# Kernel optimization log

Measured on AMD Instinct MI355X. Metric: run time of the kernel, lower is better.

The kernel has to match this reference:

```python
import jax, jax.numpy as jnp
from jax import lax
import numpy as np

D_MODEL = 2048
BATCH = 8
SEQ = 2048
DEPTH = 2

GRID_W = 64
CTX_LEN = 256
N_MOD = 9
D_FF = 5632
LN_EPS = 1e-5
DEEPNORM_ALPHA = (2 * DEPTH) ** 0.25
DEEPNORM_BETA = (8 * DEPTH) ** -0.25
FFN_RES = 0.5

A_HEADS = 8
A_KV_HEADS = 2
A_GROUP = A_HEADS // A_KV_HEADS
A_HEAD_DIM = 128
A_Q_DIM = A_HEADS * A_HEAD_DIM
A_KV_DIM = A_KV_HEADS * A_HEAD_DIM
WINDOW = 128
A_BLOCK = 128
N_SIDE = -(-WINDOW // A_BLOCK)
ROPE_BASE = 10000.0
MASK_VALUE = -1e30

R_HEAD_DIM = 64
R_DIM = D_MODEL // 2
R_HEADS = R_DIM // R_HEAD_DIM
DECAY_LORA = 96
ICLR_LORA = 96
GATE_LORA = 256
CONV_W = 3
R_GN_EPS = 64e-5

G_HEADS = 4
G_KEY_DIM = D_MODEL // 2
G_VAL_DIM = D_MODEL
G_DK = G_KEY_DIM // G_HEADS
G_DV = G_VAL_DIM // G_HEADS
G_GATE_RANK = 16
G_GATE_NORM = 16.0
G_CHUNK = 64
G_EPS = 1e-5

ATT_SPLIT = (A_Q_DIM, A_KV_DIM, A_KV_DIM)
RWKV_SPLIT = (R_DIM, R_DIM, R_DIM, 2 * DECAY_LORA, 2 * ICLR_LORA, GATE_LORA)
GLA_SPLIT = (G_KEY_DIM, G_KEY_DIM, G_VAL_DIM, G_VAL_DIM, 2 * G_GATE_RANK)
GATE_SPLIT = (D_MODEL, D_MODEL, D_MODEL)
ATT_COLS = sum(ATT_SPLIT)
RWKV_COLS = sum(RWKV_SPLIT)
GLA_COLS = sum(GLA_SPLIT)
GATE_COLS = sum(GATE_SPLIT)
GROUP_SPLIT = (ATT_COLS, RWKV_COLS, GLA_COLS, GATE_COLS)
IN_COLS = sum(GROUP_SPLIT)


def _split(z, sizes):
    idx = [int(i) for i in np.cumsum(sizes)[:-1]]
    return jnp.split(z, idx, axis=-1)


def _heads(t, n_heads):
    return t.reshape(*t.shape[:-1], n_heads, t.shape[-1] // n_heads)


def _layer_norm(x):
    xf = x.astype(jnp.float32)
    mu = jnp.mean(xf, -1, keepdims=True)
    var = jnp.mean(jnp.square(xf - mu), -1, keepdims=True)
    return ((xf - mu) * lax.rsqrt(var + LN_EPS)).astype(x.dtype)


def _post_norm(x_res, y, g, b):
    return _layer_norm(DEEPNORM_ALPHA * x_res + y) * g + b


def _modulate(x, shift, scale):
    return _layer_norm(x) * (1 + scale) + shift


def _swiglu(h, w_gu, w_down):
    gate, up = jnp.split(h @ w_gu, 2, axis=-1)
    return (jax.nn.silu(gate) * up) @ w_down


def _ffn_sublayer(x, shift, scale, gate, w_gu, w_down, g, b):
    y = _swiglu(_modulate(x, shift, scale), w_gu, w_down)
    return _post_norm(x, FFN_RES * gate * y, g, b)


def _axial_rope(n, dtype):
    rows = n // GRID_W
    row = jnp.repeat(jnp.arange(rows, dtype=jnp.float32), GRID_W)
    col = jnp.tile(jnp.arange(GRID_W, dtype=jnp.float32), rows)
    n_freq = A_HEAD_DIM // 4
    inv_freq = ROPE_BASE ** (-jnp.arange(n_freq, dtype=jnp.float32) / n_freq)
    ang = jnp.stack([row, col], -1)[:, :, None] * inv_freq
    return jnp.cos(ang)[:, None].astype(dtype), jnp.sin(ang)[:, None].astype(dtype)


def _apply_rope(x, cos, sin):
    xr = x.reshape(*x.shape[:-1], 2, 2, A_HEAD_DIM // 4)
    x1, x2 = xr[..., 0, :], xr[..., 1, :]
    out = jnp.stack([x1 * cos - x2 * sin, x2 * cos + x1 * sin], axis=-2)
    return out.reshape(x.shape)


def _window_attention_latent(q, q_plain, k, v, k_ctx, v_ctx, sink):
    B, S = q.shape[:2]
    C = k_ctx.shape[1]
    nb = S // A_BLOCK
    n_band = 2 * N_SIDE + 1
    band = n_band * A_BLOCK
    scale = A_HEAD_DIM ** -0.5
    qb = q.reshape(B, nb, A_BLOCK, A_KV_HEADS, A_GROUP, A_HEAD_DIM)
    qpb = q_plain.reshape(B, nb, A_BLOCK, A_KV_HEADS, A_GROUP, A_HEAD_DIM)
    pad = ((0, 0), (N_SIDE * A_BLOCK, N_SIDE * A_BLOCK), (0, 0), (0, 0))
    kp = jnp.pad(k, pad).reshape(B, nb + 2 * N_SIDE, A_BLOCK, A_KV_HEADS, A_HEAD_DIM)
    vp = jnp.pad(v, pad).reshape(B, nb + 2 * N_SIDE, A_BLOCK, A_KV_HEADS, A_HEAD_DIM)
    kband = jnp.concatenate([kp[:, j:j + nb] for j in range(n_band)], axis=2)
    vband = jnp.concatenate([vp[:, j:j + nb] for j in range(n_band)], axis=2)
    s_loc = jnp.einsum('bnqhgd,bnkhd->bnhgqk', qb, kband).astype(jnp.float32) * scale
    blk = jnp.arange(nb)[:, None, None]
    qpos = blk * A_BLOCK + jnp.arange(A_BLOCK)[None, :, None]
    kpos = (blk - N_SIDE) * A_BLOCK + jnp.arange(band)[None, None, :]
    valid = (jnp.abs(qpos - kpos) <= WINDOW) & (kpos >= 0) & (kpos < S)
    s_loc = jnp.where(valid[None, :, None, None], s_loc, MASK_VALUE)
    s_ctx = jnp.einsum('bnqhgd,bchd->bnhgqc', qpb, k_ctx).astype(jnp.float32) * scale
    s_sink = jnp.broadcast_to(sink.reshape(A_KV_HEADS, A_GROUP, 1, 1).astype(jnp.float32),
                              s_loc.shape[:-1] + (1,))
    p = jax.nn.softmax(jnp.concatenate([s_loc, s_ctx, s_sink], axis=-1), axis=-1)
    p_loc = p[..., :band].astype(v.dtype)
    p_ctx = p[..., band:band + C].astype(v.dtype)
    o = (jnp.einsum('bnhgqk,bnkhd->bnqhgd', p_loc, vband)
         + jnp.einsum('bnhgqc,bchd->bnqhgd', p_ctx, v_ctx))
    return o.reshape(B, S, A_Q_DIM)


def _context_attention(q, k, v, sink):
    B, C = q.shape[:2]
    qg = q.reshape(B, C, A_KV_HEADS, A_GROUP, A_HEAD_DIM)
    s = jnp.einsum('bqhgd,bkhd->bhgqk', qg, k).astype(jnp.float32) * (A_HEAD_DIM ** -0.5)
    s_sink = jnp.broadcast_to(sink.reshape(A_KV_HEADS, A_GROUP, 1, 1).astype(jnp.float32),
                              s.shape[:-1] + (1,))
    p = jax.nn.softmax(jnp.concatenate([s, s_sink], axis=-1), axis=-1)
    o = jnp.einsum('bhgqk,bkhd->bqhgd', p[..., :C].astype(v.dtype), v)
    return o.reshape(B, C, A_Q_DIM)


def _centred_dwconv(z, w):
    L = z.shape[1]
    pad = CONV_W // 2
    zp = jnp.pad(z, ((0, 0), (pad, pad), (0, 0)))
    out = zp[:, 0:L] * w[0]
    for i in range(1, CONV_W):
        out = out + zp[:, i:i + L] * w[i]
    return out


def _rwkv_inputs(z, p):
    z = _centred_dwconv(z, p['rwkv_conv'])
    r, k, v, wc, ac, gc = _split(z, RWKV_SPLIT)
    wc = jnp.split(wc, 2, axis=-1)
    ac = jnp.split(ac, 2, axis=-1)
    g = jax.nn.sigmoid(gc) @ p['rwkv_g2']
    kk = _heads((k * p['rwkv_k_k']).astype(jnp.float32), R_HEADS)
    kk = kk / jnp.maximum(jnp.linalg.norm(kk, axis=-1, keepdims=True), 1e-12)
    dirs = []
    for d in range(2):
        w = -jax.nn.softplus(-(p['rwkv_w0'][d] + jnp.tanh(wc[d]) @ p['rwkv_w2'][d])) - 0.5
        decay = jnp.exp(-jnp.exp(w.astype(jnp.float32)))
        a = jax.nn.sigmoid(p['rwkv_a0'][d] + ac[d] @ p['rwkv_a2'][d])
        kd = k * (1 + (a - 1) * p['rwkv_k_a'])
        dirs.append((_heads(decay, R_HEADS), _heads(kd, R_HEADS), _heads(a, R_HEADS)))
    return _heads(r, R_HEADS), _heads(v, R_HEADS), kk, g, dirs


def _rwkv7_scan(r, decay, k, v, kk, a, s0, reverse):
    dt = r.dtype
    xs = tuple(jnp.moveaxis(t.astype(jnp.float32), 1, 0) for t in (r, decay, k, v, kk, a))

    def step(s, inp):
        r_t, w_t, k_t, v_t, kk_t, a_t = inp
        sa = jnp.einsum('bhij,bhj->bhi', s, -kk_t)
        s = (s * w_t[:, :, None, :] + sa[..., None] * (kk_t * a_t)[:, :, None, :]
             + v_t[..., None] * k_t[:, :, None, :])
        return s, jnp.einsum('bhij,bhj->bhi', s, r_t)

    s_fin, ys = lax.scan(step, s0, xs, reverse=reverse)
    return jnp.moveaxis(ys, 0, 1).astype(dt), s_fin


def _rwkv_output(ys, r, v, kds, g, p, dtype):
    o = (ys[0] + ys[1]).astype(jnp.float32)
    mu = jnp.mean(o, -1, keepdims=True)
    var = jnp.mean(jnp.square(o - mu), -1, keepdims=True)
    o = (o - mu) * lax.rsqrt(var + R_GN_EPS)
    o = o * p['rwkv_ln_w'].reshape(R_HEADS, R_HEAD_DIM) + p['rwkv_ln_b'].reshape(R_HEADS, R_HEAD_DIM)
    bonus = sum(jnp.sum(r * kd * p['rwkv_r_k'], axis=-1, keepdims=True) * v for kd in kds)
    B, L = o.shape[:2]
    return ((o + bonus).reshape(B, L, R_DIM) * g).astype(dtype)


def _rwkv_mixer(z_lat, z_ctx, p, with_ctx_out):
    r_c, v_c, kk_c, g_c, dirs_c = _rwkv_inputs(z_ctx, p)
    r_l, v_l, kk_l, g_l, dirs_l = _rwkv_inputs(z_lat, p)
    s0 = jnp.zeros((z_lat.shape[0], R_HEADS, R_HEAD_DIM, R_HEAD_DIM), jnp.float32)
    ys_l, ys_c = [], []
    for d in range(2):
        rev = d == 1
        dec_c, k_c, a_c = dirs_c[d]
        y_c, s_c = _rwkv7_scan(r_c, dec_c, k_c, v_c, kk_c, a_c, s0, rev)
        dec_l, k_l, a_l = dirs_l[d]
        y_l, _ = _rwkv7_scan(r_l, dec_l, k_l, v_l, kk_l, a_l, s_c, rev)
        ys_c.append(y_c)
        ys_l.append(y_l)
    out_l = _rwkv_output(ys_l, r_l, v_l, [dl[1] for dl in dirs_l], g_l, p, z_lat.dtype)
    out_c = _rwkv_output(ys_c, r_c, v_c, [dc[1] for dc in dirs_c], g_c, p, z_ctx.dtype) if with_ctx_out else None
    return out_l, out_c


def _gla_inputs(z, p):
    q, k, v, g, ac = _split(z, GLA_SPLIT)
    ac = jnp.split(ac, 2, axis=-1)
    q = _heads(q, G_HEADS) * (G_DK ** -0.5)
    log_a = [_heads(jax.nn.log_sigmoid((ac[d] @ p['gla_wa2'][d] + p['gla_ba'][d]).astype(jnp.float32))
                    / G_GATE_NORM, G_HEADS) for d in range(2)]
    return q, _heads(k, G_HEADS), _heads(v, G_HEADS), g, log_a


def _gla_chunked(q, k, v, log_a, s0):
    dt = v.dtype
    B, L, H, _ = q.shape
    Dv = v.shape[-1]
    nc = L // G_CHUNK

    def chunks(t):
        return t.reshape(B, nc, G_CHUNK, H, t.shape[-1]).astype(jnp.float32)
# ... rest of the reference not shown
```

## Files before the change

kernel.hip:

```cpp
#include <hip/hip_runtime.h>
#include <cstdio>
#include <cstdint>

#define GAS __attribute__((address_space(1)))
#define LAS __attribute__((address_space(3)))
typedef unsigned short bf16;
typedef unsigned v4u __attribute__((ext_vector_type(4)));
typedef unsigned v2u __attribute__((ext_vector_type(2)));
typedef float f32x4 __attribute__((ext_vector_type(4)));
typedef float f32x2 __attribute__((ext_vector_type(2)));
typedef short bf16x8 __attribute__((ext_vector_type(8)));

__device__ __forceinline__ float bf2f(unsigned short b) { return __builtin_bit_cast(float, ((unsigned)b) << 16); }
__device__ __forceinline__ float bflo(unsigned w) { return __builtin_bit_cast(float, w << 16); }
__device__ __forceinline__ float bfhi(unsigned w) { return __builtin_bit_cast(float, w & 0xffff0000u); }
__device__ __forceinline__ unsigned f2bf(float f) { unsigned u = __builtin_bit_cast(unsigned, f); return (u + 0x7fffu + ((u >> 16) & 1u)) >> 16; }
__device__ __forceinline__ unsigned pk2(float lo, float hi) { return f2bf(lo) | (f2bf(hi) << 16); }
__device__ __forceinline__ float wave_sum(float v) {
#pragma unroll
    for (int o = 1; o < 64; o <<= 1) v += __shfl_xor(v, o);
    return v;
}
__device__ __forceinline__ float fsigmoid(float x) { return 1.0f / (1.0f + __expf(-x)); }
__device__ __forceinline__ float fsilu(float x) { return x / (1.0f + __expf(-x)); }
__device__ __forceinline__ float fsoftplus(float x) { return fmaxf(x, 0.f) + __logf(1.0f + __expf(-fabsf(x))); }
__device__ __forceinline__ float ftanh(float x) { const float e = __expf(-2.0f * fabsf(x)); const float t = (1.0f - e) / (1.0f + e); return x < 0.f ? -t : t; }

namespace pg8 {
#define PG8_LAS __attribute__((address_space(3)))
typedef unsigned short bf16_t;
typedef short bf16x8 __attribute__((ext_vector_type(8)));
typedef float f32x4 __attribute__((ext_vector_type(4)));
typedef unsigned u32x4 __attribute__((ext_vector_type(4)));
constexpr int BM = 256, BK = 64, HALF = 128, HTB = HALF * BK * 2  , STAGE_BYTES = 8 * HTB, NXCD = 8, WGM = 8;

__host__ __device__ __forceinline__ int lds_byte(int r, int c) { const int st = (r >> 4) * 2 + (c >> 5), rr = r & 15, cc = c & 31, ob = rr * 64 + cc * 2; return st * 1024 + (ob ^ (((ob >> 9) & 1) << 5)); }
__host__ __device__ __forceinline__ void stage_rc(int b, int& R, int& C) { const int st = b / 1024, sb = b % 1024, swz = sb ^ (((sb >> 9) & 1) << 5); R = (st >> 1) * 16 + swz / 64; C = (st & 1) * 32 + (swz % 64) / 2; }
__host__ __device__ __forceinline__ int perm32(int rho) { const int n = rho >> 4, i = rho & 15; return 8 * (i >> 2) + 4 * n + (i & 3); }

struct Unit { int pm, pn; };
struct Gemm { const bf16_t* A; const bf16_t* Bt; int M, N, K, lda, ldb; };

struct StaticOrder {
    int nM, nN, nwg, G, c;
    __host__ __device__ void init(int M, int N, int G_, int c_) { nM = M / BM; nN = N / BM; nwg = nM * nN; G = G_; c = c_; }
    __host__ __device__ bool next(int i, Unit& u) const {
        const long L = (long)i * G + c; if (L >= nwg) return false;
        int wgid = (int)L; { const int q = nwg / NXCD, r = nwg % NXCD, xcd = wgid % NXCD, off = wgid / NXCD; wgid = (xcd < r ? xcd * (q + 1) : r * (q + 1) + (xcd - r) * q) + off; }
        const int nig = WGM * nN, gid = wgid / nig, fm = gid * WGM, gsz = (nM - fm) < WGM ? (nM - fm) : WGM;
        u.pm = fm + ((wgid % nig) % gsz); u.pn = (wgid % nig) / gsz; return true;
    }
    __device__ __forceinline__ void a_ready(const Unit&) const {}
    __device__ __forceinline__ void done(const Unit&) const {}
};

__device__ __forceinline__ unsigned cvt_pk_bf16(float lo, float hi) { unsigned r; asm volatile("v_cvt_pk_bf16_f32 %0, %1, %2" : "=v"(r) : "v"(lo), "v"(hi)); return r; }

#define EPI_ROWS_BEGIN \
    _Pragma("unroll") for (int ai = 0; ai < 2; ++ai) _Pragma("unroll") for (int m = 0; m < 4; ++m) { const int row = u.pm * BM + ai * HALF + wr * 64 + m * 16 + fr;
#define EPI_ROWS_END }

template <int ACT, size_t O0, size_t O1, size_t O2, int T1, int T2, int L0, int L1, int L2> struct EpiBf16Seg {
    static constexpr bool PERM = true, AFTER_DRAIN = false;
    unsigned char* ws;
    __device__ __forceinline__ void operator()(const f32x4 (&acc)[2][2][4][2], const Unit& u, int wr, int wc, int fr, int fq) const {
        const size_t off = u.pn >= T2 ? O2 : (u.pn >= T1 ? O1 : O0); const int l = u.pn >= T2 ? L2 : (u.pn >= T1 ? L1 : L0), tb = u.pn >= T2 ? T2 : (u.pn >= T1 ? T1 : 0);
        bf16_t* base = (bf16_t*)(ws + off);
        const int col0 = (u.pn - tb) * BM + wc * 32 + 8 * fq;
        EPI_ROWS_BEGIN
            bf16_t* rowp = base + (size_t)row * l + col0;
#pragma unroll
            for (int bj = 0; bj < 2; ++bj) { f32x4 v0 = acc[ai][bj][m][0], v1 = acc[ai][bj][m][1];
                if (ACT == 1) {
#pragma unroll
                    for (int j = 0; j < 4; ++j) { v0[j] = fsigmoid(v0[j]); v1[j] = fsigmoid(v1[j]); } }
                u32x4 w; w.x = cvt_pk_bf16(v0[0], v0[1]); w.y = cvt_pk_bf16(v0[2], v0[3]); w.z = cvt_pk_bf16(v1[0], v1[1]); w.w = cvt_pk_bf16(v1[2], v1[3]);
                *(u32x4*)(rowp + bj * HALF) = w; }
        EPI_ROWS_END
    }
};
struct EpiSwiglu {
    static constexpr bool PERM = true, AFTER_DRAIN = false;
    bf16_t* H; int ldh;
    __device__ __forceinline__ void operator()(const f32x4 (&acc)[2][2][4][2], const Unit& u, int wr, int wc, int fr, int fq) const {
        const int col0 = u.pn * HALF + wc * 32 + 8 * fq;
        EPI_ROWS_BEGIN
            f32x4 g0 = acc[ai][0][m][0], g1 = acc[ai][0][m][1]; const f32x4 u0 = acc[ai][1][m][0], u1 = acc[ai][1][m][1];
#pragma unroll
            for (int j = 0; j < 4; ++j) { g0[j] = fsilu(g0[j]) * u0[j]; g1[j] = fsilu(g1[j]) * u1[j]; }
            u32x4 w; w.x = cvt_pk_bf16(g0[0], g0[1]); w.y = cvt_pk_bf16(g0[2], g0[3]); w.z = cvt_pk_bf16(g1[0], g1[1]); w.w = cvt_pk_bf16(g1[2], g1[3]);
            *(u32x4*)(H + (size_t)row * ldh + col0) = w;
        EPI_ROWS_END
    }
};
struct EpiResid {
    static constexpr bool PERM = true, AFTER_DRAIN = false;
    float* xl; float* xc; const float* mods; int kmod; float alpha, coef;
    __device__ __forceinline__ void operator()(const f32x4 (&acc)[2][2][4][2], const Unit& u, int wr, int wc, int fr, int fq) const {
        const int bsel = u.pm < 64 ? (u.pm >> 3) : 8;
        const float* mp = mods + (size_t)bsel * (9 * 2048) + kmod * 2048;
        float* xb = u.pm < 64 ? xl : xc - (size_t)16384 * 2048;
        const int col0 = u.pn * BM + wc * 32 + 8 * fq;
        f32x4 mv[2][2];
#pragma unroll
        for (int bj = 0; bj < 2; ++bj)
#pragma unroll
            for (int n = 0; n < 2; ++n) mv[bj][n] = *(const f32x4*)(mp + col0 + bj * HALF + 4 * n) * coef;
        EPI_ROWS_BEGIN
            float* rowp = xb + (size_t)row * 2048 + col0;
#pragma unroll
            for (int bj = 0; bj < 2; ++bj)
#pragma unroll
                for (int n = 0; n < 2; ++n) { f32x4* p = (f32x4*)(rowp + bj * HALF + 4 * n); const f32x4 x = *p; *p = x * alpha + mv[bj][n] * acc[ai][bj][m][n]; }
            asm volatile("" ::: "memory");
        EPI_ROWS_END
    }
};
template <int MODE> struct EpiBranch {
    static constexpr bool PERM = true, AFTER_DRAIN = false;
    const bf16_t* GT; int ldg, goff; float* T; bf16_t* O;
    __device__ __forceinline__ void operator()(const f32x4 (&acc)[2][2][4][2], const Unit& u, int wr, int wc, int fr, int fq) const {
        const int col0 = u.pn * BM + wc * 32 + 8 * fq;
        EPI_ROWS_BEGIN
#pragma unroll
            for (int bj = 0; bj < 2; ++bj) {
                const u32x4 gw = *(const u32x4*)(GT + (size_t)row * ldg + goff + col0 + bj * HALF);
                f32x4 g0 = (f32x4){bflo(gw.x), bfhi(gw.x), bflo(gw.y), bfhi(gw.y)}, g1 = (f32x4){bflo(gw.z), bfhi(gw.z), bflo(gw.w), bfhi(gw.w)};
                f32x4 v0 = g0 * acc[ai][bj][m][0], v1 = g1 * acc[ai][bj][m][1];
                float* tp = T + (size_t)row * 2048 + col0 + bj * HALF;
                if (MODE >= 1) { v0 += *(const f32x4*)tp; v1 += *(const f32x4*)(tp + 4); }
                if (MODE <= 1) { *(f32x4*)tp = v0; *(f32x4*)(tp + 4) = v1; }
                else { u32x4 w; w.x = cvt_pk_bf16(v0[0], v0[1]); w.y = cvt_pk_bf16(v0[2], v0[3]); w.z = cvt_pk_bf16(v1[0], v1[1]); w.w = cvt_pk_bf16(v1[2], v1[3]);
                    *(u32x4*)(O + (size_t)row * 2048 + col0 + bj * HALF) = w; }
            }
            asm volatile("" ::: "memory");
        EPI_ROWS_END
    }
};
template <int MODE> struct EpiLora {
// ... 604 lines not shown
            const unsigned vv0[4] = {rv0.x, rv0.y, rv0.z, rv0.w}, vv1[4] = {rv1.x, rv1.y, rv1.z, rv1.w};
#pragma unroll
            for (int x = 0; x < 4; ++x) {
                ST_(unsigned short, a_pvt + (2 * x) * GT_LD * 2) = (unsigned short)(vv0[x] & 0xffffu);
                ST_(unsigned short, a_pvt + (2 * x + 1) * GT_LD * 2) = (unsigned short)(vv0[x] >> 16);
                ST_(unsigned short, a_pvt + (2 * x) * GT_LD * 2 + 64) = (unsigned short)(vv1[x] & 0xffffu);
                ST_(unsigned short, a_pvt + (2 * x + 1) * GT_LD * 2 + 64) = (unsigned short)(vv1[x] >> 16);
            }
        }
        __syncthreads();
        if (chunk + 1 < 36) GLA_ISSUE(chunk + 1);
#pragma unroll
        for (int tt = 0; tt < 2; ++tt) {
            const int t = 2 * w + tt, jt = t >> 2, it = t & 3;
            f32x4 acc = (f32x4){0.f, 0.f, 0.f, 0.f};
            if (jt <= it) {
                const unsigned ak = a_f8 + G_KI + jt * (16 * GQ_LD * 2), aq = a_f8 + G_QD + it * (16 * GQ_LD * 2);
#pragma unroll
                for (int s = 0; s < 8; ++s) {
                    const bf16x8 a = LD_(bf16x8, ak + 64 * s);
                    const bf16x8 bb = LD_(bf16x8, aq + 64 * s);
                    acc = __builtin_amdgcn_mfma_f32_16x16x32_bf16(a, bb, acc, 0, 0, 0);
                }
            }
            const int i = 16 * it + l16, j0 = 16 * jt + 4 * g;
            const float m0 = (j0 + 0 <= i) ? acc[0] : 0.f, m1 = (j0 + 1 <= i) ? acc[1] : 0.f, m2 = (j0 + 2 <= i) ? acc[2] : 0.f, m3 = (j0 + 3 <= i) ? acc[3] : 0.f;
            ST_(v2u, G_AM + (i * GT_LD + j0) * 2) = (v2u){pg8::cvt_pk_bf16(m0, m1), pg8::cvt_pk_bf16(m2, m3)};
        }
        __syncthreads();
        {
            f32x4 O[4];
#pragma unroll
            for (int mt = 0; mt < 4; ++mt) O[mt] = (f32x4){0.f, 0.f, 0.f, 0.f};
#pragma unroll
            for (int s = 0; s < 8; ++s) {
                const bf16x8 bs = pack8(S[2 * s], S[2 * s + 1]);
#pragma unroll
                for (int mt = 0; mt < 4; ++mt) {
                    const v2u a0 = LD_(v2u, a_f4 + (16 * mt * GQ_LD + 32 * s) * 2);
                    const v2u a1 = LD_(v2u, a_f4 + (16 * mt * GQ_LD + 32 * s + 16) * 2);
                    const bf16x8 a = __builtin_bit_cast(bf16x8, (v4u){a0.x, a0.y, a1.x, a1.y});
                    O[mt] = __builtin_amdgcn_mfma_f32_16x16x32_bf16(a, bs, O[mt], 0, 0, 0);
                }
                asm volatile("" ::: "memory");
            }
            const unsigned avt = a_t8 + G_VT + w * (16 * GT_LD * 2);
            const bf16x8 vb0 = LD_(bf16x8, avt);
            const bf16x8 vb1 = LD_(bf16x8, avt + 64);
#pragma unroll
            for (int mt = 0; mt < 4; ++mt) {
                const bf16x8 a0 = LD_(bf16x8, a_t8 + G_AM + mt * (16 * GT_LD * 2));
                O[mt] = __builtin_amdgcn_mfma_f32_16x16x32_bf16(a0, vb0, O[mt], 0, 0, 0);
                if (mt >= 2) { const bf16x8 a1 = LD_(bf16x8, a_t8 + G_AM + mt * (16 * GT_LD * 2) + 64);
                    O[mt] = __builtin_amdgcn_mfma_f32_16x16x32_bf16(a1, vb1, O[mt], 0, 0, 0); }
            }
            if (!(last && chunk < 4)) {
                bf16* yp = YG + (size_t)(r0 + sgn * 4 * g) * 2048 + h * 512 + dvs * 128 + 16 * w + l16;
                const long sy = (long)sgn * 2048;
#pragma unroll
                for (int mt = 0; mt < 4; ++mt) {
#pragma unroll
                    for (int r = 0; r < 4; ++r) { asm volatile("" : "+v"(yp)); yp[(long)r * sy] = (bf16)f2bf(O[mt][r]); }
                    yp += 16 * sy;
                }
            }
#pragma unroll
            for (int t = 0; t < 16; ++t) {
                const bf16x8 a0 = LD_(bf16x8, a_t8 + G_KT + t * (16 * GT_LD * 2));
                const bf16x8 a1 = LD_(bf16x8, a_t8 + G_KT + t * (16 * GT_LD * 2) + 64);
                S[t] = __builtin_amdgcn_mfma_f32_16x16x32_bf16(a0, vb0, S[t], 0, 0, 0);
                S[t] = __builtin_amdgcn_mfma_f32_16x16x32_bf16(a1, vb1, S[t], 0, 0, 0);
                const f32x4 eb = LD_(f32x4, a_ebl + 64 * t);
                S[t] = S[t] * eb;
                asm volatile("" ::: "memory");
            }
        }
        __syncthreads();
    }
#undef GLA_ISSUE
}
#undef LD_
#undef ST_

__device__ __forceinline__ void ld32bf(const bf16* p, float (&d)[32], float sc) {
#pragma unroll
    for (int i = 0; i < 4; ++i) { const v4u w = ((const v4u*)p)[i];
        d[8 * i + 0] = bflo(w.x) * sc; d[8 * i + 1] = bfhi(w.x) * sc; d[8 * i + 2] = bflo(w.y) * sc; d[8 * i + 3] = bfhi(w.y) * sc;
        d[8 * i + 4] = bflo(w.z) * sc; d[8 * i + 5] = bfhi(w.z) * sc; d[8 * i + 6] = bflo(w.w) * sc; d[8 * i + 7] = bfhi(w.w) * sc; }
}
__device__ __forceinline__ float dot32bf(const bf16* p, const float (&q)[32]) {
    float s0 = 0.f, s1 = 0.f;
#pragma unroll
    for (int i = 0; i < 4; ++i) { const v4u w = ((const v4u*)p)[i];
        s0 += q[8 * i + 0] * bflo(w.x); s1 += q[8 * i + 1] * bfhi(w.x); s0 += q[8 * i + 2] * bflo(w.y); s1 += q[8 * i + 3] * bfhi(w.y);
        s0 += q[8 * i + 4] * bflo(w.z); s1 += q[8 * i + 5] * bfhi(w.z); s0 += q[8 * i + 6] * bflo(w.w); s1 += q[8 * i + 7] * bfhi(w.w); }
    return s0 + s1;
}
__device__ __forceinline__ void attn_key(float s, bool valid, const bf16* vp, float& mx, float& lsum, float (&o)[32]) {
    s = red4(s);
    s = valid ? s : -1e30f;
    const float mn = fmaxf(mx, s);
    const float corr = __expf(mx - mn), p = __expf(s - mn);
    lsum = lsum * corr + p; mx = mn;
    if (__builtin_amdgcn_ballot_w64(corr != 1.0f) != 0ull) {
#pragma unroll
        for (int i = 0; i < 32; ++i) o[i] *= corr; }
#pragma unroll
    for (int i = 0; i < 4; ++i) { const v4u w = ((const v4u*)vp)[i];
        o[8 * i + 0] += p * bflo(w.x); o[8 * i + 1] += p * bfhi(w.x); o[8 * i + 2] += p * bflo(w.y); o[8 * i + 3] += p * bfhi(w.y);
        o[8 * i + 4] += p * bflo(w.z); o[8 * i + 5] += p * bfhi(w.z); o[8 * i + 6] += p * bflo(w.w); o[8 * i + 7] += p * bfhi(w.w); }
}
__device__ __forceinline__ void attn_store(bf16* op, const float (&o)[32], float inv) {
#pragma unroll
    for (int i = 0; i < 4; ++i) { v4u w; w.x = pk2(o[8 * i] * inv, o[8 * i + 1] * inv); w.y = pk2(o[8 * i + 2] * inv, o[8 * i + 3] * inv); w.z = pk2(o[8 * i + 4] * inv, o[8 * i + 5] * inv); w.w = pk2(o[8 * i + 6] * inv, o[8 * i + 7] * inv);
        ((v4u*)op)[i] = w; }
}
__device__ __forceinline__ void attn_item(const Frame& F, ArgsRef A, int l, int item) {
    const int lane = F.lane, qi = lane >> 2, part = lane & 3;
    bf16* ZA = RGN(bf16, R_ZA); const bf16* QR = RGN(bf16, R_QR); const bf16* KR = RGN(bf16, R_KR);
    const float scale = 0.08838834764831845f;
    float o[32];
#pragma unroll
    for (int i = 0; i < 32; ++i) o[i] = 0.f;
    if (item < 8192) {
        const int qb = item & 127, hq = (item >> 7) & 7, b = item >> 10, hk = hq >> 2;
        const int t = qb * 16 + qi, m = b * SEQ + t;
        float mx = A.in[11][l * 8 + hq], lsum = 1.f;
        {
            float qr[32]; ld32bf(QR + (size_t)m * 1024 + hq * 128 + part * 32, qr, scale);
            const int j0 = (qb * 16 - 128) > 0 ? (qb * 16 - 128) : 0, j1 = (qb * 16 + 15 + 128) < (SEQ - 1) ? (qb * 16 + 15 + 128) : (SEQ - 1);
            for (int j = j0; j <= j1; ++j) {
                const float s = dot32bf(KR + (size_t)(b * SEQ + j) * 256 + hk * 128 + part * 32, qr);
                const int dlt = t - j; const bool valid = dlt <= 128 && dlt >= -128;
                attn_key(s, valid, ZA + (size_t)(b * SEQ + j) * ZA_W + 1280 + hk * 128 + part * 32, mx, lsum, o);
            }
        }
        {
            float qp[32]; ld32bf(ZA + (size_t)m * ZA_W + hq * 128 + part * 32, qp, scale);
            for (int c = 0; c < CL; ++c) {
                const bf16* kr = ZA + (size_t)(ML + b * CL + c) * ZA_W + 1024 + hk * 128 + part * 32;
                const float s = dot32bf(kr, qp);
                attn_key(s, true, kr + 256, mx, lsum, o);
            }
        }
        attn_store(ZA + (size_t)m * ZA_W + hq * 128 + part * 32, o, 1.0f / lsum);
    } else {
        const int it = item - 8192; const int qb = it & 15, hq = (it >> 4) & 7, b = it >> 7, hk = hq >> 2;
        const int m = ML + b * CL + qb * 16 + qi;
        float mx = A.in[11][l * 8 + hq], lsum = 1.f;
        float qp[32]; ld32bf(ZA + (size_t)m * ZA_W + hq * 128 + part * 32, qp, scale);
        for (int c = 0; c < CL; ++c) {
            const bf16* kr = ZA + (size_t)(ML + b * CL + c) * ZA_W + 1024 + hk * 128 + part * 32;
            const float s = dot32bf(kr, qp);
            attn_key(s, true, kr + 256, mx, lsum, o);
        }
        attn_store(ZA + (size_t)m * ZA_W + hq * 128 + part * 32, o, 1.0f / lsum);
    }
}

__device__ __forceinline__ void phase_mix(const Frame& F, ArgsRef A, int l, bool last) {
#ifndef ONLY_GLA
    for (int item = F.bid; item < 256; item += F.G) rwkv_scan_item(F, A, l, item, last);
#endif
    for (int item = F.bid; item < 256; item += F.G) gla_chunk_item(F, item, last);
#ifdef ONLY_GLA
    return;
#endif
    const int gw = F.bid * NWAVES + F.wave, NGW = F.G * NWAVES;
    const int nitems = last ? 8192 : 8192 + 1024;
    for (int item = gw; item < nitems; item += NGW) attn_item(F, A, l, item);
}

__device__ __forceinline__ void phase_mixout(const Frame& F, ArgsRef A, int l, int nrows) {
    const int gw = F.bid * NWAVES + F.wave, NGW = F.G * NWAVES, lane = F.lane;
    {
        const bf16* ZR = RGN(bf16, R_ZR); const bf16* AA = RGN(bf16, R_AA); const float* Y = RGN(float, R_Y); const bf16* G = RGN(bf16, R_G); bf16* ORW = RGN(bf16, R_ORW);
        const float* cw = A.in[12] + (size_t)l * 3 * RW_COLS; const float* k_a = A.in[19] + l * 1024; const float* r_k = A.in[20] + l * 1024;
        const float* lnw = A.in[21] + l * 1024; const float* lnb = A.in[22] + l * 1024;
        for (int it = gw; it < nrows * 16; it += NGW) {
            const int m = it >> 4, h = it & 15, ch = h * 64 + lane;
            int idx, len; if (m < ML) { idx = m & (SEQ - 1); len = SEQ; } else { idx = (m - ML) & (CL - 1); len = CL; }
            const float o = Y[(size_t)m * 1024 + ch] + Y[((size_t)MT + m) * 1024 + ch];
            const float mean = wave_sum(o) * (1.f / 64.f); const float dv = o - mean; const float var = wave_sum(dv * dv) * (1.f / 64.f);
            const float on = dv * (1.f / sqrtf(var + 64e-5f)) * lnw[ch] + lnb[ch];
            const bf16* z = ZR + (size_t)m * ZR_W + ch;
            float r = bf2f(z[0]) * cw[RW_COLS + ch], k = bf2f(z[1024]) * cw[RW_COLS + 1024 + ch], v = bf2f(z[2048]) * cw[RW_COLS + 2048 + ch];
            if (idx > 0) { r += bf2f(z[-ZR_W]) * cw[ch]; k += bf2f(z[1024 - ZR_W]) * cw[1024 + ch]; v += bf2f(z[2048 - ZR_W]) * cw[2048 + ch]; }
            if (idx < len - 1) { r += bf2f(z[ZR_W]) * cw[2 * RW_COLS + ch]; k += bf2f(z[1024 + ZR_W]) * cw[2 * RW_COLS + 1024 + ch]; v += bf2f(z[2048 + ZR_W]) * cw[2 * RW_COLS + 2048 + ch]; }
            const float a0 = bf2f(AA[(size_t)m * 1024 + ch]), a1 = bf2f(AA[((size_t)MT + m) * 1024 + ch]);
            const float kaw = k_a[ch]; const float kd0 = k * (1.f + (a0 - 1.f) * kaw), kd1 = k * (1.f + (a1 - 1.f) * kaw);
            const float bs = wave_sum(r * (kd0 + kd1) * r_k[ch]);
            const float res = (on + bs * v) * bf2f(G[(size_t)m * 1024 + ch]);
            ORW[(size_t)m * 1024 + ch] = (bf16)f2bf(res);
        }
    }
    {
        const bf16* YG = RGN(bf16, R_YG); const bf16* ZG = RGN(bf16, R_ZG); bf16* OGL = RGN(bf16, R_OGL); const float* nw = A.in[25] + l * 512;
        const f32x4 nw0 = *(const f32x4*)(nw + lane * 8), nw1 = *(const f32x4*)(nw + lane * 8 + 4);
        for (int it = gw; it < nrows * 4; it += NGW) {
            const int m = it >> 2, h = it & 3;
            const v4u ya = *(const v4u*)(YG + (size_t)m * 2048 + h * 512 + lane * 8), yb = *(const v4u*)(YG + ((size_t)MT + m) * 2048 + h * 512 + lane * 8);
            f32x4 y0 = (f32x4){bflo(ya.x) + bflo(yb.x), bfhi(ya.x) + bfhi(yb.x), bflo(ya.y) + bflo(yb.y), bfhi(ya.y) + bfhi(yb.y)};
            f32x4 y1 = (f32x4){bflo(ya.z) + bflo(yb.z), bfhi(ya.z) + bfhi(yb.z), bflo(ya.w) + bflo(yb.w), bfhi(ya.w) + bfhi(yb.w)};
            const float ss = wave_sum((y0.x * y0.x + y0.y * y0.y) + (y0.z * y0.z + y0.w * y0.w) + (y1.x * y1.x + y1.y * y1.y) + (y1.z * y1.z + y1.w * y1.w));
            const float rs = 1.f / sqrtf(ss * (1.f / 512.f) + 1e-5f);
            const v4u gw4 = *(const v4u*)(ZG + (size_t)m * ZG_W + 4096 + h * 512 + lane * 8);
            const f32x4 g0 = (f32x4){bflo(gw4.x), bfhi(gw4.x), bflo(gw4.y), bfhi(gw4.y)}, g1 = (f32x4){bflo(gw4.z), bfhi(gw4.z), bflo(gw4.w), bfhi(gw4.w)};
            y0 = y0 * rs * nw0; y1 = y1 * rs * nw1;
            v4u w; w.x = pk2(y0.x * fsilu(g0.x), y0.y * fsilu(g0.y)); w.y = pk2(y0.z * fsilu(g0.z), y0.w * fsilu(g0.w));
            w.z = pk2(y1.x * fsilu(g1.x), y1.y * fsilu(g1.y)); w.w = pk2(y1.z * fsilu(g1.z), y1.w * fsilu(g1.w));
            *(v4u*)(OGL + (size_t)m * 2048 + h * 512 + lane * 8) = w;
        }
    }
}


#ifndef MK_ONE_LAUNCH
#define MK_ONE_LAUNCH 1
#endif

template <int K> __device__ __forceinline__ void run_phase(const Frame& F, ArgsRef A, int l) {
    const float* mods = WSP(float, WS_MODS);
    bf16* HB = WSP(bf16, WS_HB);
    const bool last = (l == DEPTH - 1);
    const float* mods_l = mods + (size_t)l * 9 * 18432;
    const float* lng = A.in[6] + (size_t)l * 3 * D; const float* lnb = A.in[7] + (size_t)l * 3 * D;
    const int nrows = last ? ML : MT;
    if constexpr (K == -1) phase_init(F, A);
    if constexpr (K == 0) {
        if (l > 0) phase_ln<true, true>(F, MT, lng - D, lnb - D, mods_l, 0, 1);
        else phase_ln<false, true>(F, MT, nullptr, nullptr, mods_l, 0, 1);
        phase_convert(F, A, l, 0, 3);
    }
    if constexpr (K == 1 || K == 12) { const int M = (K == 1) ? MT : nrows; pg8::Gemm g{HB, RGN(bf16, R_WGU), M, 2 * FF, D, D, D}; pg8::StaticOrder S; S.init(M, 2 * FF, F.G, F.bid);
        pg8::EpiSwiglu E{RGN(bf16, R_H), FF}; pg8::gemm_phase<pg8::EpiSwiglu, pg8::StaticOrder, true, true>(F.lds, g, S, E, F.tid); }
    if constexpr (K == 2 || K == 13) { const int M = (K == 2) ? MT : nrows; pg8::Gemm g{RGN(bf16, R_H), RGN(bf16, R_WDN), M, D, FF, FF, FF}; pg8::StaticOrder S; S.init(M, D, F.G, F.bid);
        pg8::EpiResid E{F.out, WSP(float, WS_XC), mods_l, (K == 2) ? 2 : 8, ALPHA, 0.5f}; pg8::gemm_phase<pg8::EpiResid, pg8::StaticOrder, true, true>(F.lds, g, S, E, F.tid); }
    if constexpr (K == 3) phase_ln<true, true>(F, MT, lng, lnb, mods_l, 3, 4);
    if constexpr (K == 4) { pg8::Gemm g{HB, WSP(bf16, WS_WM + WM_IN), MT, NMIX, D, D, D}; pg8::StaticOrder S; S.init(MT, NMIX, F.G, F.bid);
        typedef pg8::EpiBf16Seg<0, WS_R + R_ZA, WS_R + R_ZR, WS_R + R_ZG, 6, 21, ZA_W, ZR_W, ZG_W> EpiWin; EpiWin E{F.ws};
        pg8::gemm_phase<EpiWin, pg8::StaticOrder, true, true>(F.lds, g, S, E, F.tid); }
    if constexpr (K == 5) phase_prep(F, A, l);
    if constexpr (K == 6) {
        { pg8::Gemm g{RGN(bf16, R_LA), WSP(bf16, WS_WM + WM_LW), MT, 2048, 256, LA_W, 256}; pg8::StaticOrder S; S.init(MT, 2048, F.G, F.bid);
          pg8::EpiLora<0> E{RGN(float, R_WDEC), nullptr, A.in[13] + (size_t)l * 2048, (size_t)MT * 1024}; pg8::gemm_phase<pg8::EpiLora<0>, pg8::StaticOrder, true, true>(F.lds, g, S, E, F.tid); }
    }
    if constexpr (K == 15) {
        { pg8::Gemm g{RGN(bf16, R_LA) + 256, WSP(bf16, WS_WM + WM_LA), MT, 2048, 256, LA_W, 256}; pg8::StaticOrder S; S.init(MT, 2048, F.G, F.bid);
          pg8::EpiLora<1> E{nullptr, RGN(bf16, R_AA), A.in[15] + (size_t)l * 2048, (size_t)MT * 1024}; pg8::gemm_phase<pg8::EpiLora<1>, pg8::StaticOrder, true, true>(F.lds, g, S, E, F.tid); }
    }
    if constexpr (K == 16) {
        { pg8::Gemm g{RGN(bf16, R_LA) + 512, WSP(bf16, WS_WM + WM_LG), MT, 1024, 256, LA_W, 256}; pg8::StaticOrder S; S.init(MT, 1024, F.G, F.bid);
          pg8::EpiLora<2> E{nullptr, RGN(bf16, R_G), nullptr, 0}; pg8::gemm_phase<pg8::EpiLora<2>, pg8::StaticOrder, true, true>(F.lds, g, S, E, F.tid); }
// ... 112 lines not shown
```

Measured before the change: 19.29 ms.

## Rewrite windowed GQA attention as block-level MFMA flash attention with LDS tiles

Replaces the per-wave scalar attention (one key at a time, four lanes per query, FP32 dot products) with a block-level flash-attention item. Each block handles a 64-query tile for one KV head, stages 64-key K and V-transpose tiles in LDS with register prefetch, and computes scores and P·V with 32x32x16 bf16 MFMA, using an exp2-based online softmax. Wave reductions switch from shuffles to DPP plus readlane, and the bf16 pack uses a compiler conversion instead of inline asm. In exchange, probabilities are rounded to bf16 before P·V, masked-out keys inside the band tiles are computed and then discarded, and the loop adds block-wide syncs per tile.

```diff
diff --git a/kernel.hip b/kernel.hip
--- a/kernel.hip
+++ b/kernel.hip
@@ -16,11 +16,20 @@
 __device__ __forceinline__ float bfhi(unsigned w) { return __builtin_bit_cast(float, w & 0xffff0000u); }
 __device__ __forceinline__ unsigned f2bf(float f) { unsigned u = __builtin_bit_cast(unsigned, f); return (u + 0x7fffu + ((u >> 16) & 1u)) >> 16; }
 __device__ __forceinline__ unsigned pk2(float lo, float hi) { return f2bf(lo) | (f2bf(hi) << 16); }
+template <int CTRL, int ROW_MASK> __device__ __forceinline__ float dppf(float v) {
+    return __builtin_bit_cast(float, __builtin_amdgcn_update_dpp(0, __builtin_bit_cast(int, v), CTRL, ROW_MASK, 0xF, false)); }
 __device__ __forceinline__ float wave_sum(float v) {
-#pragma unroll
-    for (int o = 1; o < 64; o <<= 1) v += __shfl_xor(v, o);
-    return v;
-}
+    v += dppf<0xB1, 0xF>(v);
+    v += dppf<0x4E, 0xF>(v);
+    v += dppf<0x141, 0xF>(v);
+    v += dppf<0x140, 0xF>(v);
+    v += dppf<0x142, 0xA>(v);
+    v += dppf<0x143, 0xC>(v);
+    return __builtin_bit_cast(float, __builtin_amdgcn_readlane(__builtin_bit_cast(int, v), 63));
+}
+__device__ __forceinline__ void half_swap(float& a, float& b) { asm volatile("v_nop\n\tv_nop\n\tv_permlane32_swap_b32 %0, %1\n\tv_nop\n\tv_nop" : "+v"(a), "+v"(b)); }
+__device__ __forceinline__ float xhalf_max(float v) { float a = v, b = v; half_swap(a, b); return fmaxf(a, b); }
+__device__ __forceinline__ float xhalf_sum(float v) { float a = v, b = v; half_swap(a, b); return a + b; }
 __device__ __forceinline__ float fsigmoid(float x) { return 1.0f / (1.0f + __expf(-x)); }
 __device__ __forceinline__ float fsilu(float x) { return x / (1.0f + __expf(-x)); }
 __device__ __forceinline__ float fsoftplus(float x) { return fmaxf(x, 0.f) + __logf(1.0f + __expf(-fabsf(x))); }
@@ -54,7 +63,9 @@
     __device__ __forceinline__ void done(const Unit&) const {}
 };
 
-__device__ __forceinline__ unsigned cvt_pk_bf16(float lo, float hi) { unsigned r; asm volatile("v_cvt_pk_bf16_f32 %0, %1, %2" : "=v"(r) : "v"(lo), "v"(hi)); return r; }
+typedef __bf16 bf2_t_ __attribute__((ext_vector_type(2)));
+typedef float f2_t_ __attribute__((ext_vector_type(2)));
+__device__ __forceinline__ unsigned cvt_pk_bf16(float lo, float hi) { const f2_t_ v = {lo, hi}; return __builtin_bit_cast(unsigned, __builtin_convertvector(v, bf2_t_)); }
 
 #define EPI_ROWS_BEGIN \
     _Pragma("unroll") for (int ai = 0; ai < 2; ++ai) _Pragma("unroll") for (int m = 0; m < 4; ++m) { const int row = u.pm * BM + ai * HALF + wr * 64 + m * 16 + fr;
@@ -825,81 +836,141 @@
 #undef LD_
 #undef ST_
 
-__device__ __forceinline__ void ld32bf(const bf16* p, float (&d)[32], float sc) {
-#pragma unroll
-    for (int i = 0; i < 4; ++i) { const v4u w = ((const v4u*)p)[i];
-        d[8 * i + 0] = bflo(w.x) * sc; d[8 * i + 1] = bfhi(w.x) * sc; d[8 * i + 2] = bflo(w.y) * sc; d[8 * i + 3] = bfhi(w.y) * sc;
-        d[8 * i + 4] = bflo(w.z) * sc; d[8 * i + 5] = bfhi(w.z) * sc; d[8 * i + 6] = bflo(w.w) * sc; d[8 * i + 7] = bfhi(w.w) * sc; }
-}
-__device__ __forceinline__ float dot32bf(const bf16* p, const float (&q)[32]) {
-    float s0 = 0.f, s1 = 0.f;
-#pragma unroll
-    for (int i = 0; i < 4; ++i) { const v4u w = ((const v4u*)p)[i];
-        s0 += q[8 * i + 0] * bflo(w.x); s1 += q[8 * i + 1] * bfhi(w.x); s0 += q[8 * i + 2] * bflo(w.y); s1 += q[8 * i + 3] * bfhi(w.y);
-        s0 += q[8 * i + 4] * bflo(w.z); s1 += q[8 * i + 5] * bfhi(w.z); s0 += q[8 * i + 6] * bflo(w.w); s1 += q[8 * i + 7] * bfhi(w.w); }
-    return s0 + s1;
-}
-__device__ __forceinline__ void attn_key(float s, bool valid, const bf16* vp, float& mx, float& lsum, float (&o)[32]) {
-    s = red4(s);
-    s = valid ? s : -1e30f;
-    const float mn = fmaxf(mx, s);
-    const float corr = __expf(mx - mn), p = __expf(s - mn);
-    lsum = lsum * corr + p; mx = mn;
-    if (__builtin_amdgcn_ballot_w64(corr != 1.0f) != 0ull) {
-#pragma unroll
-        for (int i = 0; i < 32; ++i) o[i] *= corr; }
-#pragma unroll
-    for (int i = 0; i < 4; ++i) { const v4u w = ((const v4u*)vp)[i];
-        o[8 * i + 0] += p * bflo(w.x); o[8 * i + 1] += p * bfhi(w.x); o[8 * i + 2] += p * bflo(w.y); o[8 * i + 3] += p * bfhi(w.y);
-        o[8 * i + 4] += p * bflo(w.z); o[8 * i + 5] += p * bfhi(w.z); o[8 * i + 6] += p * bflo(w.w); o[8 * i + 7] += p * bfhi(w.w); }
-}
-__device__ __forceinline__ void attn_store(bf16* op, const float (&o)[32], float inv) {
-#pragma unroll
-    for (int i = 0; i < 4; ++i) { v4u w; w.x = pk2(o[8 * i] * inv, o[8 * i + 1] * inv); w.y = pk2(o[8 * i + 2] * inv, o[8 * i + 3] * inv); w.z = pk2(o[8 * i + 4] * inv, o[8 * i + 5] * inv); w.w = pk2(o[8 * i + 6] * inv, o[8 * i + 7] * inv);
-        ((v4u*)op)[i] = w; }
-}
-__device__ __forceinline__ void attn_item(const Frame& F, ArgsRef A, int l, int item) {
-    const int lane = F.lane, qi = lane >> 2, part = lane & 3;
+constexpr int AK_LD = 136, AV_LD = 68;
+constexpr int A_K = 0, A_VT = A_K + 64 * AK_LD * 2, A_END = A_VT + 128 * AV_LD * 2;
+static_assert(A_END <= RING_BYTES, "attention LDS map");
+typedef float f32x16 __attribute__((ext_vector_type(16)));
+#define LD_(T, addr) (*(const LAS T*)(L + (addr)))
+#define ST_(T, addr) (*(LAS T*)(L + (addr)))
+__device__ __forceinline__ void attn_mfma_item(const Frame& F, ArgsRef A, int l, int item) {
+    LAS unsigned char* L = F.lds;
+    const int tid = F.tid, lane = F.lane, w = F.wave, l32 = lane & 31, g = lane >> 5;
     bf16* ZA = RGN(bf16, R_ZA); const bf16* QR = RGN(bf16, R_QR); const bf16* KR = RGN(bf16, R_KR);
-    const float scale = 0.08838834764831845f;
-    float o[32];
-#pragma unroll
-    for (int i = 0; i < 32; ++i) o[i] = 0.f;
-    if (item < 8192) {
-        const int qb = item & 127, hq = (item >> 7) & 7, b = item >> 10, hk = hq >> 2;
-        const int t = qb * 16 + qi, m = b * SEQ + t;
-        float mx = A.in[11][l * 8 + hq], lsum = 1.f;
+    const bool isctx = item >= 512;
+    int b, hk, t0;
+    if (!isctx) { b = item >> 6; hk = (item >> 5) & 1; t0 = (item & 31) * 64; }
+    else { const int it = item - 512; b = it >> 3; hk = (it >> 2) & 1; t0 = (it & 3) * 64; }
+    const int hq = hk * 4 + (w >> 1), tq = t0 + 32 * (w & 1) + l32;
+    const size_t qrow = isctx ? (size_t)(ML + b * CL + tq) : (size_t)(b * SEQ + tq);
+    const float C2 = 0.08838834764831845f * 1.4426950408889634f;
+    const int skey = tid >> 3, sc = tid & 7;
+    const unsigned a_sk = opq(A_K + (skey * AK_LD + 8 * sc) * 2);
+    const unsigned a_sv = opq(A_VT + ((8 * sc) * AV_LD + skey) * 2);
+    const unsigned a_kf = opq(A_K + (l32 * AK_LD + 8 * g) * 2);
+    const unsigned a_vf = opq(A_VT + (l32 * AV_LD + 4 * g) * 2);
+    bf16x8 qf[8];
+    {
+        const bf16* qp = (isctx ? (const bf16*)ZA + qrow * ZA_W : QR + qrow * 1024) + hq * 128 + 8 * g;
+#pragma unroll
+        for (int s = 0; s < 8; ++s) qf[s] = *(const bf16x8*)(qp + 16 * s);
+    }
+    float mrun = A.in[11][l * 8 + hq] * 1.4426950408889634f, lsum = (g == 0) ? 1.f : 0.f;
+    f32x16 O[4];
+#pragma unroll
+    for (int mt = 0; mt < 4; ++mt)
+#pragma unroll
+        for (int r = 0; r < 16; ++r) O[mt][r] = 0.f;
+    int tfirst = isctx ? 5 : 0;
+    if (!isctx) { while (t0 - 128 + 64 * tfirst < 0) ++tfirst; }
+    v4u pk0, pk1, pv0, pv1;
+#define ATT_PREFETCH(tile) do { const bf16 *kp_, *vp_; \
+        if ((tile) < 5) { const size_t r_ = (size_t)(b * SEQ + t0 - 128 + 64 * (tile) + skey); kp_ = KR + r_ * 256 + hk * 128 + 8 * sc; vp_ = ZA + r_ * ZA_W + 1280 + hk * 128 + 8 * sc; } \
+        else { const size_t r_ = (size_t)(ML + b * CL + 64 * ((tile) - 5) + skey); kp_ = ZA + r_ * ZA_W + 1024 + hk * 128 + 8 * sc; vp_ = kp_ + 256; } \
+        pk0 = *(const v4u*)kp_; pk1 = *(const v4u*)(kp_ + 64); pv0 = *(const v4u*)vp_; pv1 = *(const v4u*)(vp_ + 64); } while (0)
+    int tile = tfirst;
+    ATT_PREFETCH(tile);
+    bool plainq = isctx;
+    while (tile < 9) {
+        __syncthreads();
+        ST_(v4u, a_sk) = pk0; ST_(v4u, a_sk + 128) = pk1;
         {
-            float qr[32]; ld32bf(QR + (size_t)m * 1024 + hq * 128 + part * 32, qr, scale);
-            const int j0 = (qb * 16 - 128) > 0 ? (qb * 16 - 128) : 0, j1 = (qb * 16 + 15 + 128) < (SEQ - 1) ? (qb * 16 + 15 + 128) : (SEQ - 1);
-            for (int j = j0; j <= j1; ++j) {
-                const float s = dot32bf(KR + (size_t)(b * SEQ + j) * 256 + hk * 128 + part * 32, qr);
-                const int dlt = t - j; const bool valid = dlt <= 128 && dlt >= -128;
-                attn_key(s, valid, ZA + (size_t)(b * SEQ + j) * ZA_W + 1280 + hk * 128 + part * 32, mx, lsum, o);
-            }
-        }
-        {
-            float qp[32]; ld32bf(ZA + (size_t)m * ZA_W + hq * 128 + part * 32, qp, scale);
-            for (int c = 0; c < CL; ++c) {
-                const bf16* kr = ZA + (size_t)(ML + b * CL + c) * ZA_W + 1024 + hk * 128 + part * 32;
-                const float s = dot32bf(kr, qp);
-                attn_key(s, true, kr + 256, mx, lsum, o);
-            }
-        }
-        attn_store(ZA + (size_t)m * ZA_W + hq * 128 + part * 32, o, 1.0f / lsum);
-    } else {
-        const int it = item - 8192; const int qb = it & 15, hq = (it >> 4) & 7, b = it >> 7, hk = hq >> 2;
-        const int m = ML + b * CL + qb * 16 + qi;
-        float mx = A.in[11][l * 8 + hq], lsum = 1.f;
-        float qp[32]; ld32bf(ZA + (size_t)m * ZA_W + hq * 128 + part * 32, qp, scale);
-        for (int c = 0; c < CL; ++c) {
-            const bf16* kr = ZA + (size_t)(ML + b * CL + c) * ZA_W + 1024 + hk * 128 + part * 32;
-            const float s = dot32bf(kr, qp);
-            attn_key(s, true, kr + 256, mx, lsum, o);
-        }
-        attn_store(ZA + (size_t)m * ZA_W + hq * 128 + part * 32, o, 1.0f / lsum);
-    }
-}
+            const unsigned vv0[4] = {pv0.x, pv0.y, pv0.z, pv0.w}, vv1[4] = {pv1.x, pv1.y, pv1.z, pv1.w};
+#pragma unroll
+            for (int x = 0; x < 4; ++x) {
+                ST_(unsigned short, a_sv + (2 * x) * AV_LD * 2) = (unsigned short)(vv0[x] & 0xffffu);
+                ST_(unsigned short, a_sv + (2 * x + 1) * AV_LD * 2) = (unsigned short)(vv0[x] >> 16);
+                ST_(unsigned short, a_sv + (64 + 2 * x) * AV_LD * 2) = (unsigned short)(vv1[x] & 0xffffu);
+                ST_(unsigned short, a_sv + (64 + 2 * x + 1) * AV_LD * 2) = (unsigned short)(vv1[x] >> 16);
+            }
+        }
+        __syncthreads();
+        const int cur = tile;
+        int nxt = cur + 1;
+        if (nxt < 5 && t0 - 128 + 64 * nxt >= SEQ) nxt = 5;
+        if (nxt < 9) ATT_PREFETCH(nxt);
+        if (cur >= 5 && !plainq) {
+            const bf16* qp = (const bf16*)ZA + qrow * ZA_W + hq * 128 + 8 * g;
+#pragma unroll
+            for (int s = 0; s < 8; ++s) qf[s] = *(const bf16x8*)(qp + 16 * s);
+            plainq = true;
+        }
+        f32x16 sc0, sc1;
+#pragma unroll
+        for (int r = 0; r < 16; ++r) { sc0[r] = 0.f; sc1[r] = 0.f; }
+#pragma unroll
+        for (int s = 0; s < 8; ++s) {
+            const bf16x8 k0 = LD_(bf16x8, a_kf + 32 * s), k1 = LD_(bf16x8, a_kf + 32 * AK_LD * 2 + 32 * s);
+            sc0 = __builtin_amdgcn_mfma_f32_32x32x16_bf16(k0, qf[s], sc0, 0, 0, 0);
+            sc1 = __builtin_amdgcn_mfma_f32_32x32x16_bf16(k1, qf[s], sc1, 0, 0, 0);
+        }
+        float tmax = -3.0e38f;
+        if (cur < 5) {
+            const int kbase = t0 - 128 + 64 * cur - tq + 4 * g;
+#pragma unroll
+            for (int r = 0; r < 16; ++r) { const int d0 = kbase + 8 * (r >> 2) + (r & 3), d1 = d0 + 32;
+                sc0[r] = (d0 >= -128 && d0 <= 128) ? sc0[r] * C2 : -1.0e30f; sc1[r] = (d1 >= -128 && d1 <= 128) ? sc1[r] * C2 : -1.0e30f; }
+        } else {
+#pragma unroll
+            for (int r = 0; r < 16; ++r) { sc0[r] *= C2; sc1[r] *= C2; }
+        }
+#pragma unroll
+        for (int r = 0; r < 16; ++r) tmax = fmaxf(tmax, fmaxf(sc0[r], sc1[r]));
+        tmax = xhalf_max(tmax);
+        const float mnew = fmaxf(mrun, tmax);
+        const float corr = exp2f(mrun - mnew);
+        mrun = mnew;
+        float ps = 0.f;
+#pragma unroll
+        for (int r = 0; r < 16; ++r) { sc0[r] = exp2f(sc0[r] - mnew); sc1[r] = exp2f(sc1[r] - mnew); ps += sc0[r] + sc1[r]; }
+        lsum = lsum * corr + ps;
+        if (__builtin_amdgcn_ballot_w64(corr != 1.0f) != 0ull) {
+#pragma unroll
+            for (int mt = 0; mt < 4; ++mt)
+#pragma unroll
+                for (int r = 0; r < 16; ++r) O[mt][r] *= corr;
+        }
+#pragma unroll
+        for (int u = 0; u < 2; ++u)
+#pragma unroll
+            for (int s = 0; s < 2; ++s) {
+                v4u pw;
+                if (u == 0) { pw.x = pg8::cvt_pk_bf16(sc0[8 * s + 0], sc0[8 * s + 1]); pw.y = pg8::cvt_pk_bf16(sc0[8 * s + 2], sc0[8 * s + 3]); pw.z = pg8::cvt_pk_bf16(sc0[8 * s + 4], sc0[8 * s + 5]); pw.w = pg8::cvt_pk_bf16(sc0[8 * s + 6], sc0[8 * s + 7]); }
+                else { pw.x = pg8::cvt_pk_bf16(sc1[8 * s + 0], sc1[8 * s + 1]); pw.y = pg8::cvt_pk_bf16(sc1[8 * s + 2], sc1[8 * s + 3]); pw.z = pg8::cvt_pk_bf16(sc1[8 * s + 4], sc1[8 * s + 5]); pw.w = pg8::cvt_pk_bf16(sc1[8 * s + 6], sc1[8 * s + 7]); }
+                const bf16x8 pb = __builtin_bit_cast(bf16x8, pw);
+#pragma unroll
+                for (int mt = 0; mt < 4; ++mt) {
+                    const v2u a0 = LD_(v2u, a_vf + (32 * mt * AV_LD + 32 * u + 16 * s) * 2);
+                    const v2u a1 = LD_(v2u, a_vf + (32 * mt * AV_LD + 32 * u + 16 * s + 8) * 2);
+                    const bf16x8 av = __builtin_bit_cast(bf16x8, (v4u){a0.x, a0.y, a1.x, a1.y});
+                    O[mt] = __builtin_amdgcn_mfma_f32_32x32x16_bf16(av, pb, O[mt], 0, 0, 0);
+                }
+            }
+        tile = nxt;
+    }
+#undef ATT_PREFETCH
+    lsum = xhalf_sum(lsum);
+    const float inv = 1.0f / lsum;
+    bf16* op = ZA + qrow * ZA_W + hq * 128 + 4 * g;
+#pragma unroll
+    for (int mt = 0; mt < 4; ++mt)
+#pragma unroll
+        for (int i = 0; i < 4; ++i) {
+            v2u o; o.x = pg8::cvt_pk_bf16(O[mt][4 * i] * inv, O[mt][4 * i + 1] * inv); o.y = pg8::cvt_pk_bf16(O[mt][4 * i + 2] * inv, O[mt][4 * i + 3] * inv);
+            *(v2u*)(op + 32 * mt + 8 * i) = o;
+        }
+}
+#undef LD_
+#undef ST_
 
 __device__ __forceinline__ void phase_mix(const Frame& F, ArgsRef A, int l, bool last) {
 #ifndef ONLY_GLA
@@ -909,9 +980,8 @@
 #ifdef ONLY_GLA
     return;
 #endif
-    const int gw = F.bid * NWAVES + F.wave, NGW = F.G * NWAVES;
-    const int nitems = last ? 8192 : 8192 + 1024;
-    for (int item = gw; item < nitems; item += NGW) attn_item(F, A, l, item);
+    const int nitems = last ? 512 : 576;
+    for (int item = F.bid; item < nitems; item += F.G) attn_mfma_item(F, A, l, item);
 }
 
 __device__ __forceinline__ void phase_mixout(const Frame& F, ArgsRef A, int l, int nrows) {
```

Measured after the change: 15.44 ms. 20.0% less time.
